# Kernel optimization log

Measured on AMD Instinct MI355X. Metric: run time of the kernel, lower is better.

Reference implementation:

```python
"""Interleaved hybrid decoder trunk: RWKV-7 time mixing and DeepSeek-style sparse attention
(lightning indexer + top-k gathered MLA/MQA attention with a shared T5 relative bias), each
followed by a causal depthwise-conv gated FFN, with DeepNorm post-LayerNorm residuals.

Input  x: (BATCH, SEQ, D_MODEL) float32.
Output   : (BATCH, SEQ, D_MODEL).
Layer i uses mixer (i mod 2): even layers RWKV-7, odd layers DSA. All mixing is causal.
"""
import math
import jax, jax.numpy as jnp
from jax import lax

D_MODEL = 1024
BATCH = 32
SEQ = 2048
DEPTH = 4

N_MIXERS = 2
RWKV_HEAD = 64
RWKV_HEADS = D_MODEL // RWKV_HEAD
DECAY_LORA = 64
AAA_LORA = 64
MV_LORA = 32
GATE_LORA = 160
GN_EPS = 64e-5
N_RWKV_BRANCHES = 6
ATT_HEADS = 16
QK_HEAD = 64
V_HEAD = 64
Q_LORA = 256
KV_LORA = 128
IDX_HEADS = 8
IDX_DIM = 64
TOPK_MAX = 256
Q_BLOCK = 128
DSA_IN = Q_LORA + KV_LORA + IDX_DIM + IDX_HEADS
REL_BUCKETS = 32
REL_MAX_DIST = 128
D_FF = 2816
CONV_W = 3
DN_ALPHA = (2 * DEPTH) ** 0.25
DN_BETA = (8 * DEPTH) ** -0.25
LN_EPS = 1e-5


def layer_norm(x, g, b, eps=LN_EPS):
    xf = x.astype(jnp.float32)
    mu = xf.mean(-1, keepdims=True)
    var = jnp.square(xf - mu).mean(-1, keepdims=True)
    return ((xf - mu) * lax.rsqrt(var + eps) * g + b).astype(x.dtype)


def rms_norm(x, g, eps=1e-6):
    xf = x.astype(jnp.float32)
    return (xf * lax.rsqrt(jnp.square(xf).mean(-1, keepdims=True) + eps) * g).astype(x.dtype)


def token_shift(x):
    return jnp.pad(x, ((0, 0), (1, 0), (0, 0)))[:, :-1]


def t5_bucket(dist):
    n = jnp.maximum(dist, 0)
    max_exact = REL_BUCKETS // 2
    nf = jnp.maximum(n, 1).astype(jnp.float32)
    large = max_exact + (jnp.log(nf / max_exact) / math.log(REL_MAX_DIST / max_exact)
                         * (REL_BUCKETS - max_exact)).astype(jnp.int32)
    large = jnp.minimum(large, REL_BUCKETS - 1)
    return jnp.where(n < max_exact, n, large)


def _wkv7_step(state, inp):
    r_t, w_t, k_t, v_t, a_t, b_t = inp
    sa = jnp.einsum('bhvk,bhk->bhv', state, a_t)
    state = (state * w_t[:, :, None, :] + sa[..., None] * b_t[:, :, None, :]
             + v_t[..., None] * k_t[:, :, None, :])
    y = jnp.einsum('bhvk,bhk->bhv', state, r_t)
    return state, y


def rwkv7_time_mix(x, v_first, vres, mix, w_rkv, w0, w1, w2, a0, a1, a2, g1, g2,
                   k_k, k_a, r_k, lnx_g, lnx_b, w_o):
    B, S, D = x.shape
    H, N = RWKV_HEADS, RWKV_HEAD
    f32 = jnp.float32
    xx = token_shift(x) - x
    xm = x[None] + xx[None] * mix[:, None, None, :]
    r, k, v = jnp.einsum('nbsd,nde->nbse', xm[:3], w_rkv)
    xv, xw, xa, xg = xm[2], xm[3], xm[4], xm[5]
    w_log = -jax.nn.softplus(-(w0 + jnp.tanh(xw @ w1) @ w2)) - 0.5
    decay = jnp.exp(-jnp.exp(w_log.astype(f32)))
    if vres is None:
        v_first = v
    else:
        v0, v1, v2 = vres
        v = v + (v_first - v) * jax.nn.sigmoid(v0 + (xv @ v1) @ v2)
    a = jax.nn.sigmoid(a0 + (xa @ a1) @ a2)
    g = jax.nn.sigmoid(xg @ g1) @ g2
    heads = lambda t: t.reshape(B, S, H, N)
    kk = heads(k * k_k).astype(f32)
    kk = kk / jnp.maximum(jnp.sqrt(jnp.sum(kk * kk, -1, keepdims=True)), 1e-12)
    k = k * (1 + (a - 1) * k_a)
    rh, kh, vh, ah = heads(r), heads(k), heads(v), heads(a)
    tm = lambda t: jnp.moveaxis(t.astype(f32), 1, 0)
    xs = (tm(rh), tm(heads(decay)), tm(kh), tm(vh), tm(-kk), tm(kk * ah.astype(f32)))
    state0 = jnp.zeros((B, H, N, N), f32)
    _, y = lax.scan(_wkv7_step, state0, xs)
    y = jnp.moveaxis(y, 0, 1)
    mu = y.mean(-1, keepdims=True)
    var = jnp.square(y - mu).mean(-1, keepdims=True)
    y = ((y - mu) * lax.rsqrt(var + GN_EPS)).reshape(B, S, D) * lnx_g + lnx_b
    bonus = jnp.sum(rh * kh * r_k, -1, keepdims=True) * vh
    y = (y.astype(x.dtype) + bonus.reshape(B, S, D)) * g
    return y @ w_o, v_first


def dsa_attention(x, w_in, q_norm_g, kv_norm_g, w_uq, w_uk, w_uv, w_qidx, kidx_g, kidx_b,
                  rel_bias, w_o):
    B, S, D = x.shape
    H = ATT_HEADS
    topk = min(TOPK_MAX, S // 4)
    h = x @ w_in
    c_q, c_kv, k_idx, w_idx = jnp.split(
        h, [Q_LORA, Q_LORA + KV_LORA, Q_LORA + KV_LORA + IDX_DIM], axis=-1)
    c_q = rms_norm(c_q, q_norm_g)
    c_kv = rms_norm(c_kv, kv_norm_g)
    q = (c_q @ w_uq).reshape(B, S, H, QK_HEAD)
    q_idx = (c_q @ w_qidx).reshape(B, S, IDX_HEADS, IDX_DIM)
    k_idx = layer_norm(k_idx, kidx_g, kidx_b)
    w_idx = w_idx * (IDX_HEADS ** -0.5 * IDX_DIM ** -0.5)
    nb = S // Q_BLOCK
    blk = lambda t: jnp.swapaxes(t.reshape((B, nb, Q_BLOCK) + t.shape[2:]), 0, 1)
    starts = jnp.arange(nb, dtype=jnp.int32) * Q_BLOCK
    key_pos = jnp.arange(S, dtype=jnp.int32)
    qk_scale = QK_HEAD ** -0.5

    def block(args):
        q_b, qi_b, wi_b, t0 = args
        t_pos = t0 + jnp.arange(Q_BLOCK, dtype=jnp.int32)
        s_idx = jnp.einsum('bthd,bsd->bths', qi_b, k_idx)
        score = jnp.einsum('bths,bth->bts', jax.nn.relu(s_idx), wi_b).astype(jnp.float32)
        causal = key_pos[None, :] <= t_pos[:, None]
        score = jnp.where(causal[None], score, -jnp.inf)
        _, sel = lax.top_k(score, topk)
        kv_sel = jax.vmap(lambda c, i: c[i])(c_kv, sel)
        q_abs = jnp.einsum('bthd,hdc->bthc', q_b, w_uk)
        logits = jnp.einsum('bthc,btkc->bhtk', q_abs, kv_sel).astype(jnp.float32) * qk_scale
        dist = t_pos[None, :, None] - sel
        bias = rel_bias[t5_bucket(dist)].astype(jnp.float32)
        logits = logits + jnp.moveaxis(bias, -1, 1)
        logits = jnp.where((dist >= 0)[:, None], logits, -jnp.inf)
        p = jax.nn.softmax(logits, axis=-1).astype(x.dtype)
        o_lat = jnp.einsum('bhtk,btkc->bthc', p, kv_sel)
        o = jnp.einsum('bthc,hcv->bthv', o_lat, w_uv)
        return o.reshape(B, Q_BLOCK, H * V_HEAD)

    o = lax.map(block, (blk(q), blk(q_idx), blk(w_idx), starts))
    o = jnp.swapaxes(o, 0, 1).reshape(B, S, H * V_HEAD)
    return o @ w_o


def conv_ffn(x, w_up, conv_w, conv_b, w_down):
    S = x.shape[1]
    u = x @ w_up
    up = jnp.pad(u, ((0, 0), (CONV_W - 1, 0), (0, 0)))
    u = sum(up[:, j:j + S] * conv_w[j] for j in range(CONV_W)) + conv_b
    gate, val = jnp.split(u, 2, axis=-1)
    return (jax.nn.silu(gate) * val) @ w_down


def setup_inputs(seed: int = 0) -> dict:
    key = jax.random.key(seed)
    ks = iter(jax.random.split(key, 64))
    f32 = jnp.float32
    n = lambda shape, scale: scale * jax.random.normal(next(ks), shape, f32)
    D, H, N = D_MODEL, RWKV_HEADS, RWKV_HEAD
    n_rwkv = (DEPTH + 1) // 2
    n_dsa = DEPTH // 2
    n_vres = max(n_rwkv - 1, 0)
    return {
        "x": n((BATCH, SEQ, D), 1.0),
        "ln_g": 1.0 + n((DEPTH, 2, D), 0.02),
        "ln_b": n((DEPTH, 2, D), 0.02),
        "rwkv_mix": jax.random.uniform(next(ks), (n_rwkv, N_RWKV_BRANCHES, D), f32),
        "rwkv_w_rkv": n((n_rwkv, 3, D, D), D ** -0.5),
        "rwkv_w0": -1.5 + n((n_rwkv, D), 1.0),
        "rwkv_w1": n((n_rwkv, D, DECAY_LORA), D ** -0.5),
        "rwkv_w2": n((n_rwkv, DECAY_LORA, D), 0.5 * DECAY_LORA ** -0.5),
        "rwkv_a0": n((n_rwkv, D), 0.1),
        "rwkv_a1": n((n_rwkv, D, AAA_LORA), D ** -0.5),
        "rwkv_a2": n((n_rwkv, AAA_LORA, D), 0.5 * AAA_LORA ** -0.5),
        "rwkv_v0": n((n_vres, D), 0.1),
        "rwkv_v1": n((n_vres, D, MV_LORA), D ** -0.5),
        "rwkv_v2": n((n_vres, MV_LORA, D), 0.5 * MV_LORA ** -0.5),
        "rwkv_g1": n((n_rwkv, D, GATE_LORA), D ** -0.5),
        "rwkv_g2": n((n_rwkv, GATE_LORA, D), GATE_LORA ** -0.5),
        "rwkv_k_k": 0.85 + n((n_rwkv, D), 0.05),
        "rwkv_k_a": 1.0 + n((n_rwkv, D), 0.05),
        "rwkv_r_k": n((n_rwkv, H, N), 0.1),
        "rwkv_lnx_g": 1.0 + n((n_rwkv, D), 0.02),
        "rwkv_lnx_b": n((n_rwkv, D), 0.02),
        "rwkv_w_o": n((n_rwkv, D, D), DN_BETA * D ** -0.5),
        "dsa_w_in": n((n_dsa, D, DSA_IN), D ** -0.5),
        "dsa_q_norm_g": 1.0 + n((n_dsa, Q_LORA), 0.02),
        "dsa_kv_norm_g": 1.0 + n((n_dsa, KV_LORA), 0.02),
        "dsa_w_uq": n((n_dsa, Q_LORA, ATT_HEADS * QK_HEAD), Q_LORA ** -0.5),
        "dsa_w_uk": n((n_dsa, ATT_HEADS, QK_HEAD, KV_LORA), KV_LORA ** -0.5),
        "dsa_w_uv": n((n_dsa, ATT_HEADS, KV_LORA, V_HEAD), KV_LORA ** -0.5),
        "dsa_w_qidx": n((n_dsa, Q_LORA, IDX_HEADS * IDX_DIM), Q_LORA ** -0.5),
        "dsa_kidx_g": 1.0 + n((n_dsa, IDX_DIM), 0.02),
        "dsa_kidx_b": n((n_dsa, IDX_DIM), 0.02),
        "dsa_w_o": n((n_dsa, ATT_HEADS * V_HEAD, D), DN_BETA * (ATT_HEADS * V_HEAD) ** -0.5),
        "rel_bias": n((REL_BUCKETS, ATT_HEADS), 0.5),
        "ffn_w_up": n((DEPTH, D, 2 * D_FF), D ** -0.5),
        "ffn_conv_w": n((DEPTH, CONV_W, 2 * D_FF), CONV_W ** -0.5),
        "ffn_conv_b": n((DEPTH, 2 * D_FF), 0.02),
        "ffn_w_down": n((DEPTH, D_FF, D), DN_BETA * D_FF ** -0.5),
    }


def reference(x, ln_g, ln_b, rwkv_mix, rwkv_w_rkv, rwkv_w0, rwkv_w1, rwkv_w2, rwkv_a0, rwkv_a1,
              rwkv_a2, rwkv_v0, rwkv_v1, rwkv_v2, rwkv_g1, rwkv_g2, rwkv_k_k, rwkv_k_a, rwkv_r_k,
              rwkv_lnx_g, rwkv_lnx_b, rwkv_w_o, dsa_w_in, dsa_q_norm_g, dsa_kv_norm_g, dsa_w_uq,
              dsa_w_uk, dsa_w_uv, dsa_w_qidx, dsa_kidx_g, dsa_kidx_b, dsa_w_o, rel_bias,
              ffn_w_up, ffn_conv_w, ffn_conv_b, ffn_w_down):
    v_first = None
    for i in range(DEPTH):
        j = i // N_MIXERS
        if i % N_MIXERS == 0:
            vres = None if j == 0 else (rwkv_v0[j - 1], rwkv_v1[j - 1], rwkv_v2[j - 1])
            h, v_first = rwkv7_time_mix(
                x, v_first, vres, rwkv_mix[j], rwkv_w_rkv[j], rwkv_w0[j], rwkv_w1[j], rwkv_w2[j],
                rwkv_a0[j], rwkv_a1[j], rwkv_a2[j], rwkv_g1[j], rwkv_g2[j], rwkv_k_k[j],
                rwkv_k_a[j], rwkv_r_k[j], rwkv_lnx_g[j], rwkv_lnx_b[j], rwkv_w_o[j])
        else:
            h = dsa_attention(
                x, dsa_w_in[j], dsa_q_norm_g[j], dsa_kv_norm_g[j], dsa_w_uq[j], dsa_w_uk[j],
                dsa_w_uv[j], dsa_w_qidx[j], dsa_kidx_g[j], dsa_kidx_b[j], rel_bias, dsa_w_o[j])
        x = layer_norm(DN_ALPHA * x + h, ln_g[i, 0], ln_b[i, 0])
        f = conv_ffn(x, ffn_w_up[i], ffn_conv_w[i], ffn_conv_b[i], ffn_w_down[i])
        x = layer_norm(DN_ALPHA * x + f, ln_g[i, 1], ln_b[i, 1])
    return x
```

## Files before the change

kernel.hip:

```cpp
#include <hip/hip_runtime.h>
#include <hip/hip_cooperative_groups.h>
#include <cstdio>
namespace cg = cooperative_groups;

constexpr int EXTRA_SYNC = 0;
#ifndef SINGLE_LAUNCH
#define SINGLE_LAUNCH 1
#endif

#define LAS __attribute__((address_space(3)))
typedef _Float16 h16;
typedef _Float16 h16x8 __attribute__((ext_vector_type(8)));
typedef _Float16 h16x4 __attribute__((ext_vector_type(4)));
typedef _Float16 h16x2 __attribute__((ext_vector_type(2)));
typedef float f32x4 __attribute__((ext_vector_type(4)));
typedef float f32x2 __attribute__((ext_vector_type(2)));
typedef unsigned u32x4 __attribute__((ext_vector_type(4)));
typedef unsigned u32x2 __attribute__((ext_vector_type(2)));

constexpr int DM = 1024, SEQ = 2048, NBATCH = 32, MTOK = NBATCH * SEQ;
constexpr int DFF = 2816;
constexpr size_t MiB = (size_t)1 << 20;
constexpr float DN_ALPHA = 1.6817928305074290f;
constexpr int LDS_BYTES = 147456;
// ... 668 lines not shown
                const float mu = red16((y4[0] + y4[1]) + (y4[2] + y4[3])) * (1.0f / 64.0f);
                float q = 0.f;
#pragma unroll
                for (int i = 0; i < 4; ++i) { const float d = y4[i] - mu; q += d * d; }
                const float rstd = rsqrtf(red16(q) * (1.0f / 64.0f) + 64e-5f);
                const float bon = BON[tp];
                float o[4];
#pragma unroll
                for (int i = 0; i < 4; ++i) o[i] = ((y4[i] - mu) * rstd * c_lg[i] + c_lb[i] + bon * v4[i]) * g4[i];
                u32x2 w; w.x = pk2(o[0], o[1]); w.y = pk2(o[2], o[3]);
                *(u32x2*)(y16 + ((size_t)(b * 2048 + ch * 16 + tp)) * 1024 + col) = w;
            }
        }
        __syncthreads();
    }
}

__device__ __forceinline__ void dsa_norm_phase(const Params& p, int j, unsigned char* smem) {
    const int tid = opaque_tid();
    const int lane = tid & 63, wave = tid >> 6;
    const float* hin = (const float*)(p.ws + D_HIN);
    h16* cq = (h16*)(p.ws + D_CQ); h16* ckv = (h16*)(p.ws + D_CKV); h16* ckvt = (h16*)(p.ws + D_CKVT); h16* kidx = (h16*)(p.ws + D_KIDX);
    float* widx = (float*)(p.ws + D_WIDX);
    const f32x4 gq = *(const f32x4*)(p.in[23] + j * 256 + lane * 4);
    const f32x2 gkv = *(const f32x2*)(p.in[24] + j * 128 + lane * 2);
    const float gi = p.in[29][j * 64 + lane], bi = p.in[30][j * 64 + lane];
    h16* wl = (h16*)(smem + wave * 2048);
    for (int grp = blockIdx.x * 8 + wave; grp < MTOK / 8; grp += gridDim.x * 8) {
        const int r0 = grp * 8;
        for (int i = 0; i < 8; ++i) {
            const int row = r0 + i;
            const float* hp = hin + (size_t)row * 512;
            const f32x4 vq = *(const f32x4*)(hp + lane * 4);
            const f32x2 vk = *(const f32x2*)(hp + 256 + lane * 2);
            const float vi = hp[384 + lane];
            float ssq = wave_sum(vq[0] * vq[0] + vq[1] * vq[1] + vq[2] * vq[2] + vq[3] * vq[3]);
            const float rq = rsqrtf(ssq * (1.0f / 256.0f) + 1e-6f);
            u32x2 w; w.x = pk2(vq[0] * rq * gq[0], vq[1] * rq * gq[1]); w.y = pk2(vq[2] * rq * gq[2], vq[3] * rq * gq[3]);
            *(u32x2*)(cq + (size_t)row * 256 + lane * 4) = w;
            float ssk = wave_sum(vk[0] * vk[0] + vk[1] * vk[1]);
            const float rk = rsqrtf(ssk * (1.0f / 128.0f) + 1e-6f);
            const unsigned wk = pk2(vk[0] * rk * gkv[0], vk[1] * rk * gkv[1]);
            *(unsigned*)(ckv + (size_t)row * 128 + lane * 2) = wk;
            const float mu = wave_sum(vi) * (1.0f / 64.0f);
            const float dv = vi - mu;
            const float var = wave_sum(dv * dv) * (1.0f / 64.0f);
            kidx[(size_t)row * 64 + lane] = (h16)(dv * rsqrtf(var + 1e-5f) * gi + bi);
            if (lane < 8) widx[(size_t)row * 8 + lane] = hp[448 + lane] * 0.044194173824159216f;
        }
    }
}

constexpr int ROWP = 2052;
__device__ __forceinline__ unsigned fkey(float x) {
    if (x == 0.0f) x = 0.0f;
    const unsigned u = __float_as_uint(x);
    return (u & 0x80000000u) ? ~u : (u | 0x80000000u);
}
__device__ __forceinline__ void dsa_index_phase(const Params& p, unsigned char* smem) {
    const int tid = opaque_tid(), wave = tid >> 6, lane = tid & 63, r = lane & 15, q = lane >> 4;
    float* SC = (float*)smem;
    const h16* qidx = (const h16*)(p.ws + D_QIDX);
    const h16* kidx = (const h16*)(p.ws + D_KIDX);
    const float* widx = (const float*)(p.ws + D_WIDX);
    unsigned short* selout = (unsigned short*)(p.ws + D_MASK);
    for (int qi = blockIdx.x, it = 0; qi < MTOK / 16; qi += gridDim.x, ++it) {
        const int qt = (it & 1) ? ((qi & ~127) | (127 - (qi & 127))) : qi;
        const int row0 = qt * 16, b = row0 >> 11, t0 = row0 & 2047;
        const int nkt = (t0 >> 4) + 1;
        {
            h16x8 qf[8][2]; float wq[8];
#pragma unroll
            for (int h = 0; h < 8; ++h) {
#pragma unroll
                for (int kk = 0; kk < 2; ++kk) qf[h][kk] = *(const h16x8*)(qidx + (size_t)(row0 + r) * 512 + h * 64 + kk * 32 + q * 8);
                wq[h] = widx[(size_t)(row0 + r) * 8 + h];
            }
            for (int kt = wave; kt < nkt; kt += 16) {
                const bool two = (kt + 8 < nkt);
                const int s0 = kt * 16, s1 = two ? s0 + 128 : s0;
                const h16* kp = kidx + (size_t)(b * 2048 + s0 + r) * 64 + q * 8;
                const h16* kp1 = kidx + (size_t)(b * 2048 + s1 + r) * 64 + q * 8;
                const h16x8 k0 = *(const h16x8*)kp, k1 = *(const h16x8*)(kp + 32), k2 = *(const h16x8*)kp1, k3 = *(const h16x8*)(kp1 + 32);
                f32x4 sc = {0.f, 0.f, 0.f, 0.f}, sd = {0.f, 0.f, 0.f, 0.f};
#pragma unroll
                for (int h = 0; h < 8; ++h) {
                    f32x4 acc = {0.f, 0.f, 0.f, 0.f}, acd = {0.f, 0.f, 0.f, 0.f};
                    acc = __builtin_amdgcn_mfma_f32_16x16x32_f16(k0, qf[h][0], acc, 0, 0, 0);
                    acd = __builtin_amdgcn_mfma_f32_16x16x32_f16(k2, qf[h][0], acd, 0, 0, 0);
                    acc = __builtin_amdgcn_mfma_f32_16x16x32_f16(k1, qf[h][1], acc, 0, 0, 0);
                    acd = __builtin_amdgcn_mfma_f32_16x16x32_f16(k3, qf[h][1], acd, 0, 0, 0);
#pragma unroll
                    for (int jj = 0; jj < 4; ++jj) { sc[jj] += fmaxf(acc[jj], 0.f) * wq[h]; sd[jj] += fmaxf(acd[jj], 0.f) * wq[h]; }
                }
                *(f32x4*)(SC + r * ROWP + s0 + q * 4) = sc;
                if (two) *(f32x4*)(SC + r * ROWP + s1 + q * 4) = sd;
            }
        }
        __syncthreads();
        for (int qq = 0; qq < 2; ++qq) {
            const int ql = wave * 2 + qq, t = t0 + ql;
            const float* srow = SC + ql * ROWP;
            const int ni = (t >> 6) + 1;
            unsigned u[32];
#pragma unroll
            for (int i = 0; i < 32; ++i) {
                u[i] = 0u;
                if (i < ni) { const int s = i * 64 + lane; if (s <= t) u[i] = fkey(srow[s]); }
            }
            unsigned short* selrow = selout + (size_t)(row0 + ql) * 256;
            if (t < 256) {
#pragma unroll
                for (int i = 0; i < 4; ++i) { const int pp = i * 64 + lane; selrow[pp] = (unsigned short)(pp <= t ? pp : 0xFFFF); }
            } else {
                unsigned* H = (unsigned*)(smem + 16 * ROWP * 4) + wave * 256;
                unsigned prefix = 0u; int need = 256;
#pragma unroll 1
                for (int pass = 0; pass < 4; ++pass) {
                    const int shift = 24 - 8 * pass;
                    const unsigned hmask = pass == 0 ? 0u : (0xFFFFFFFFu << (shift + 8));
                    *(u32x4*)(H + lane * 4) = (u32x4){0u, 0u, 0u, 0u};
                    asm volatile("s_waitcnt lgkmcnt(0)" ::: "memory");
#pragma unroll
                    for (int i = 0; i < 32; ++i) if (i < ni) { const unsigned uu = u[i]; if (uu != 0u && (uu & hmask) == prefix) atomicAdd(H + ((uu >> shift) & 255u), 1u); }
                    asm volatile("s_waitcnt lgkmcnt(0)" ::: "memory");
                    const u32x4 hv = *(const u32x4*)(H + lane * 4);
                    const int tot = (int)(hv.x + hv.y + hv.z + hv.w);
                    int rs = tot;
                    rs += __builtin_amdgcn_update_dpp(0, rs, 0xB1, 0xF, 0xF, true);
                    rs += __builtin_amdgcn_update_dpp(0, rs, 0x4E, 0xF, 0xF, true);
                    rs += __builtin_amdgcn_update_dpp(0, rs, 0x141, 0xF, 0xF, true);
                    rs += __builtin_amdgcn_update_dpp(0, rs, 0x140, 0xF, 0xF, true);
                    int rowsel = 3, above = 0;
                    {
                        const int r3 = __builtin_amdgcn_readlane(rs, 48), r2 = __builtin_amdgcn_readlane(rs, 32), r1 = __builtin_amdgcn_readlane(rs, 16);
                        if (need > r3) { above = r3; rowsel = 2; if (need > above + r2) { above += r2; rowsel = 1; if (need > above + r1) { above += r1; rowsel = 0; } } }
                    }
                    int lsel = rowsel * 16;
                    for (int k = 15; k >= 0; --k) {
                        const int cl = __builtin_amdgcn_readlane(tot, rowsel * 16 + k);
                        if (need <= above + cl) { lsel = rowsel * 16 + k; break; }
                        above += cl;
                    }
                    const int b3 = __builtin_amdgcn_readlane((int)hv.w, lsel), b2 = __builtin_amdgcn_readlane((int)hv.z, lsel), b1 = __builtin_amdgcn_readlane((int)hv.y, lsel);
                    int bsel = 3;
                    if (need > above + b3) { above += b3; bsel = 2; if (need > above + b2) { above += b2; bsel = 1; if (need > above + b1) { above += b1; bsel = 0; } } }
                    prefix |= (unsigned)(lsel * 4 + bsel) << shift;
                    need -= above;
                }
                const unsigned T = prefix;
                int running = 0, outpos = 0;
                const unsigned long long lt = (lane == 0) ? 0ull : (~0ull >> (64 - lane));
#pragma unroll
                for (int i = 0; i < 32; ++i) {
                    if (i < ni) {
                        const unsigned long long eq = __ballot(u[i] == T);
                        const int rank = running + __popcll(eq & lt);
                        const bool sel = u[i] > T || (u[i] == T && rank < need);
                        const unsigned long long sm = __ballot(sel);
                        running += __popcll(eq);
                        if (sel) selrow[outpos + __popcll(sm & lt)] = (unsigned short)(i * 64 + lane);
                        outpos += __popcll(sm);
                    }
                }
            }
        }
        __syncthreads();
    }
}

__device__ __forceinline__ float xmax_16_32(float x) {
    const unsigned u = __builtin_bit_cast(unsigned, x);
    auto r = __builtin_amdgcn_permlane16_swap(u, u, false, false);
    float m = fmaxf(__builtin_bit_cast(float, (unsigned)r[0]), __builtin_bit_cast(float, (unsigned)r[1]));
    const unsigned u2 = __builtin_bit_cast(unsigned, m);
    auto r2 = __builtin_amdgcn_permlane32_swap(u2, u2, false, false);
    return fmaxf(__builtin_bit_cast(float, (unsigned)r2[0]), __builtin_bit_cast(float, (unsigned)r2[1]));
}
__device__ __forceinline__ float xsum_16_32(float x) {
    const unsigned u = __builtin_bit_cast(unsigned, x);
    auto r = __builtin_amdgcn_permlane16_swap(u, u, false, false);
    float m = __builtin_bit_cast(float, (unsigned)r[0]) + __builtin_bit_cast(float, (unsigned)r[1]);
    const unsigned u2 = __builtin_bit_cast(unsigned, m);
    auto r2 = __builtin_amdgcn_permlane32_swap(u2, u2, false, false);
    return __builtin_bit_cast(float, (unsigned)r2[0]) + __builtin_bit_cast(float, (unsigned)r2[1]);
}
typedef __fp16 fp16x4_t __attribute__((__vector_size__(4 * sizeof(__fp16))));
__device__ __forceinline__ unsigned off_b(unsigned row, unsigned ch) { return 256u * row + 16u * (ch ^ (((row & 3) << 2) | ((row >> 2) & 3))); }
constexpr int SA_TILE = 8192, SA_BL = 8 * 2 * SA_TILE;
static_assert(SA_BL + 16 * 132 * 4 <= LDS_BYTES, "sparse attention LDS");
__device__ __forceinline__ void dsa_attn_phase(const Params& p, int j, unsigned char* smem) {
    const int tid = opaque_tid(), wave = tid >> 6, lane = tid & 63, r = lane & 15, q = lane >> 4;
    float* BL = (float*)(smem + SA_BL);
    for (int idx = tid; idx < 16 * 129; idx += 512) {
        const int h = idx / 129, d = idx % 129;
        int bk = d;
        if (d >= 16) { bk = 16 + (int)(logf((float)d * (1.0f / 16.0f)) / 2.0794415416798357f * 16.0f); bk = bk > 31 ? 31 : bk; }
        BL[h * 132 + d] = p.in[32][bk * 16 + h] * 1.4426950408889634f;
    }
    __syncthreads();
    const h16* qabs = (const h16*)(p.ws + D_QABS);
    const h16* ckv = (const h16*)(p.ws + D_CKV);
    const unsigned short* sel = (const unsigned short*)(p.ws + D_MASK);
    h16* olatA = (h16*)(p.ws + D_HIN);
    h16* olatB = (h16*)p.out + (size_t)MTOK * 1024;
    unsigned char* tile0 = smem + wave * (2 * SA_TILE);
    const float NINF = -__builtin_inff();
    unsigned wofs[8], kofs[2][4], vofs[8][2];
#pragma unroll
    for (int i = 0; i < 8; ++i) wofs[i] = off_b(8 * q + i, r);
#pragma unroll
    for (int tt = 0; tt < 2; ++tt)
#pragma unroll
        for (int kk = 0; kk < 4; ++kk) kofs[tt][kk] = off_b(8 * (r >> 2) + 4 * tt + (r & 3), 4 * kk + q);
#pragma unroll
    for (int c = 0; c < 8; ++c)
#pragma unroll
        for (int t2 = 0; t2 < 2; ++t2) vofs[c][t2] = off_b(8 * q + 4 * t2 + (r >> 2), 2 * c + ((lane & 3) >> 1)) + 8 * (lane & 1);
    for (int row = blockIdx.x * 8 + wave; row < MTOK; row += gridDim.x * 8) {
        const int b = row >> 11, t = row & 2047;
        const int nvalid = t + 1 < 256 ? t + 1 : 256, ng = (nvalid + 31) >> 5;
        const h16* kg = ckv + (size_t)(b * 2048) * 128;
        const unsigned short* srow = sel + (size_t)row * 256;
        h16x8 qf[4];
#pragma unroll
        for (int kk = 0; kk < 4; ++kk) qf[kk] = *(const h16x8*)(qabs + (size_t)row * 2048 + r * 128 + kk * 32 + q * 8);
        f32x4 O[8];
#pragma unroll
        for (int dt = 0; dt < 8; ++dt) O[dt] = (f32x4){0.f, 0.f, 0.f, 0.f};
        float mrun = NINF, lrun = 0.f;
        u32x4 selv = *(const u32x4*)(srow + 8 * q);
        u32x4 gr[8];
#pragma unroll
        for (int i = 0; i < 8; ++i) {
            unsigned sidx = (selv[i >> 1] >> ((i & 1) * 16)) & 0xFFFFu; sidx = sidx == 0xFFFFu ? 0u : sidx;
            gr[i] = *(const u32x4*)(kg + (size_t)sidx * 128 + r * 8);
        }
        for (int g = 0; g < ng; ++g) {
            unsigned char* tile = tile0 + (g & 1) * SA_TILE;
            const u32x4 selc = selv;
#pragma unroll
            for (int i = 0; i < 8; ++i) *(u32x4*)(tile + wofs[i]) = gr[i];
            if (g + 1 < ng) {
                selv = *(const u32x4*)(srow + (g + 1) * 32 + 8 * q);
#pragma unroll
                for (int i = 0; i < 8; ++i) {
                    unsigned sidx = (selv[i >> 1] >> ((i & 1) * 16)) & 0xFFFFu; sidx = sidx == 0xFFFFu ? 0u : sidx;
                    gr[i] = *(const u32x4*)(kg + (size_t)sidx * 128 + r * 8);
                }
            }
            asm volatile("s_waitcnt lgkmcnt(0)" ::: "memory");
            f32x4 sc[2];
#pragma unroll
            for (int tt = 0; tt < 2; ++tt) {
                f32x4 acc = {0.f, 0.f, 0.f, 0.f};
#pragma unroll
                for (int kk = 0; kk < 4; ++kk) {
                    const h16x8 kf = *(const h16x8*)(tile + kofs[tt][kk]);
                    acc = __builtin_amdgcn_mfma_f32_16x16x32_f16(kf, qf[kk], acc, 0, 0, 0);
                }
                sc[tt] = acc;
            }
            float x[8]; float mx = NINF;
#pragma unroll
            for (int i = 0; i < 8; ++i) {
                const unsigned sidx = (selc[i >> 1] >> ((i & 1) * 16)) & 0xFFFFu;
                int dist = t - (int)sidx; dist = dist < 0 ? 0 : (dist > 128 ? 128 : dist);
                const float v = sc[i >> 2][i & 3] + BL[r * 132 + dist];
                const float xv = (sidx != 0xFFFFu) ? v : NINF;
                x[i] = xv; mx = fmaxf(mx, xv);
            }
            mx = xmax_16_32(mx);
            const float mnew = fmaxf(mrun, mx);
            const float mref = (mnew == NINF) ? 0.f : mnew;
            const float alpha = __builtin_amdgcn_exp2f(mrun - mref);
            mrun = mnew;
            float ps = 0.f; h16x8 pf;
#pragma unroll
            for (int i = 0; i < 8; ++i) { const float pv = __builtin_amdgcn_exp2f(x[i] - mref); ps += pv; pf[i] = (h16)pv; }
            lrun = lrun * alpha + ps;
#pragma unroll
            for (int dt = 0; dt < 8; ++dt) {
                const fp16x4_t lo = __builtin_amdgcn_ds_read_tr16_b64_v4f16((LAS fp16x4_t*)(tile + vofs[dt][0]));
                const fp16x4_t hi = __builtin_amdgcn_ds_read_tr16_b64_v4f16((LAS fp16x4_t*)(tile + vofs[dt][1]));
                const h16x4 l4 = __builtin_bit_cast(h16x4, lo), h4 = __builtin_bit_cast(h16x4, hi);
                const h16x8 vf = {l4[0], l4[1], l4[2], l4[3], h4[0], h4[1], h4[2], h4[3]};
                O[dt] *= alpha;
                O[dt] = __builtin_amdgcn_mfma_f32_16x16x32_f16(vf, pf, O[dt], 0, 0, 0);
            }
        }
        const float inv = 1.0f / xsum_16_32(lrun);
        h16* op = (row < MTOK / 2 ? olatA + (size_t)row * 2048 : olatB + (size_t)(row - MTOK / 2) * 2048) + r * 128 + q * 4;
#pragma unroll
        for (int dt = 0; dt < 8; ++dt) {
            u32x2 w; w.x = pk2(O[dt][0] * inv, O[dt][1] * inv); w.y = pk2(O[dt][2] * inv, O[dt][3] * inv);
            *(u32x2*)(op + dt * 16) = w;
        }
        asm volatile("s_waitcnt lgkmcnt(0)" ::: "memory");
    }
    __syncthreads();
}

constexpr size_t OFF_BAR = 951 * MiB;
__device__ __forceinline__ void grid_bar(unsigned* ctr, unsigned& target, unsigned nblk) {
    asm volatile("s_waitcnt vmcnt(0) lgkmcnt(0)" ::: "memory");
    __syncthreads();
    target += nblk;
    if (threadIdx.x == 0) {
        __builtin_amdgcn_fence(__ATOMIC_RELEASE, "agent");
        asm volatile("s_waitcnt vmcnt(0)" ::: "memory");
        __hip_atomic_fetch_add(ctr, 1u, __ATOMIC_RELAXED, __HIP_MEMORY_SCOPE_AGENT);
        while (__hip_atomic_load(ctr, __ATOMIC_RELAXED, __HIP_MEMORY_SCOPE_AGENT) < target) __builtin_amdgcn_s_sleep(1);
        __builtin_amdgcn_fence(__ATOMIC_ACQUIRE, "agent");
        asm volatile("s_waitcnt vmcnt(0)" ::: "memory");
    }
    __syncthreads();
}

__global__ void __launch_bounds__(512) mega_fwd(Params p) {
    extern __shared__ __attribute__((aligned(16))) unsigned char smem[];
    cg::grid_group grid = cg::this_grid();
    unsigned char* ws = p.ws;
    h16* x16 = (h16*)(ws + OFF_X16);
    unsigned* barctr = (unsigned*)(ws + OFF_BAR);
    unsigned bar_target = 0u;
    for (int ph = p.ph_lo; ph < p.ph_hi; ++ph) {
        const unsigned e = p.prog[ph];
        const int kind = e & 15, L = (e >> 4) & 3, sub = (e >> 6) & 1, j = L >> 1;
        const int nrep = 1 + (int)(e >> 7);
        for (int rep = 0; rep < nrep; ++rep) {
        if (rep) grid_bar(barctr, bar_target, gridDim.x);
        const bool isgemm = (kind == K_R1 || kind == K_R2 || kind == K_R4 || kind == K_F1 || kind == K_F3 || kind == K_D1 || kind == K_D3 || kind == K_D6);
        if (isgemm) {
            const int ngemm = (kind == K_R1) ? 2 : 1;
            for (int gi = 0; gi < ngemm; ++gi) {
            pg8::Gemm g; pg8::Epi E;
            g.M = MTOK; g.N = 1024; g.K = 1024; g.lda = 1024; g.amode = 0; g.pm0 = 0; g.A = x16; g.A2 = x16; g.Bt = x16;
            E.mode = E_RESID; E.pm0 = 0; E.j = j; E.pnoff = 0; E.fin = (L == 3 && kind == K_F3) ? 1 : 0; E.ws = ws; E.out = p.out; E.bias0 = p.in[5] + j * 1024; E.bias1 = p.in[8] + j * 1024; E.bias2 = p.in[11];
            if (kind == K_R1) {
                E.mode = E_RPROJ;
                if (gi == 0) { g.A = (const h16*)p.out; g.A2 = (const h16*)(ws + R_G16); g.Bt = w_rwkv_big(ws, j); g.N = 3072; g.amode = 2; }
                else { g.Bt = w_rwkv_l1(ws, j); g.N = 512; g.K = 2048; g.amode = 1; E.pnoff = 12; }
            } else if (kind == K_R2) {
                g.A = (const h16*)(ws + R_HACT); g.Bt = w_rwkv_l2(ws, j); g.N = (j == 0) ? 3072 : 4096; g.K = 384; g.lda = 384; E.mode = E_LORA2;
            } else if (kind == K_R4) {
                g.A = (const h16*)(ws + (j == 0 ? R_V16 : OFF_VF)); g.Bt = w_rwkv_o(ws, j);
            } else if (kind == K_F1) {
                g.Bt = w_ffn_up(ws, L); g.M = MTOK / 2; g.N = 5632; g.amode = 1; g.pm0 = sub * 128; E.mode = E_ST16;
            } else if (kind == K_F3) {
                g.A = (const h16*)(ws + F_ACT); g.Bt = w_ffn_dn(ws, L); g.M = MTOK / 2; g.K = 2816; g.lda = 2816; E.pm0 = sub * 128;
            } else if (kind == K_D1) {
                g.Bt = w_dsa_in(ws, j); g.N = 512; g.amode = 1; E.mode = E_ST32;
            } else if (kind == K_D3) {
                g.A = (const h16*)(ws + D_CQ); g.Bt = w_dsa_q(ws, j); g.N = 2560; g.K = 256; g.lda = 256; E.mode = E_QPROJ;
            } else {
                g.A = (const h16*)(ws + D_HIN); g.A2 = (const h16*)p.out + (size_t)MTOK * 1024; g.Bt = (const h16*)(ws + OFF_WOV) + (size_t)j * 2097152; g.K = 2048; g.lda = 2048; g.amode = 3;
            }
            pg8::StaticOrder S; S.init(g.M, g.N, (int)gridDim.x, (int)blockIdx.x);
#ifndef NO_GEMM
            pg8::gemm_phase((LAS unsigned char*)smem, g, S, E);
#endif
            }
        } else if (kind == K_PREP) {
#ifndef NO_PREP
            prep_phase(p, smem);
#endif
        } else if (kind == K_R0) {
            mix_phase(p, j);
        } else if (kind == K_R3) {
#ifndef NO_SCAN
            scan_phase(p, j, smem);
#endif
        } else if (kind == K_LN) {
#ifndef NO_LN
            ln_phase(p, p.in[1] + (L * 2 + sub) * 1024, p.in[2] + (L * 2 + sub) * 1024, L == 3 && sub == 1);
#endif
        } else if (kind == K_F2) {
#ifndef NO_CONV
            conv_phase(p, L);
#endif
        } else if (kind == K_D2) {
#ifndef NO_NORM
            dsa_norm_phase(p, j, smem);
#endif
        } else if (kind == K_D4) {
#ifndef NO_INDEX
            dsa_index_phase(p, smem);
#endif
        } else if (kind == K_D5) {
#ifndef NO_ATTN
            dsa_attn_phase(p, j, smem);
#endif
        }
        }
        if (ph + 1 < p.ph_hi) { if (ph == p.ph_lo) grid.sync(); else grid_bar(barctr, bar_target, gridDim.x); for (int xs = 0; xs < EXTRA_SYNC; ++xs) grid_bar(barctr, bar_target, gridDim.x); }
    }
}

extern "C" void kernel_launch(void* const* d_in, const int* in_sizes, int n_in, void* d_out, int out_size, void* d_ws, size_t ws_size, hipStream_t stream) {
    static int grid_blocks = 0;
    if (grid_blocks == 0) {
        if (n_in != 37 || ws_size < WS_NEED || out_size != MTOK * DM) { fprintf(stderr, "kernel_launch: unexpected problem (n_in %d ws %zu out %d)\n", n_in, ws_size, out_size); grid_blocks = -1; return; }
        int dev = 0, cus = 0, per_cu = 0;
        hipGetDevice(&dev);
        hipDeviceGetAttribute(&cus, hipDeviceAttributeMultiprocessorCount, dev);
        if (hipFuncSetAttribute((const void*)mega_fwd, hipFuncAttributeMaxDynamicSharedMemorySize, LDS_BYTES) != hipSuccess) { fprintf(stderr, "kernel_launch: hipFuncSetAttribute failed\n"); grid_blocks = -1; return; }
        hipOccupancyMaxActiveBlocksPerMultiprocessor(&per_cu, (const void*)mega_fwd, 512, LDS_BYTES);
        if (per_cu < 1) { fprintf(stderr, "kernel_launch: occupancy query says %d blocks/CU\n", per_cu); per_cu = 1; }
        (void)hipGetLastError();
        grid_blocks = cus * per_cu;
        fprintf(stderr, "kernel_launch: grid %d (cus %d x %d)\n", grid_blocks, cus, per_cu);
    }
    if (grid_blocks < 0) return;
    Params p{};
    for (int i = 0; i < 37; ++i) p.in[i] = (const float*)d_in[i];
    p.ws = (unsigned char*)d_ws; p.out = (float*)d_out;
    int np = 0;
    constexpr unsigned PROBE_MASK = 0u;
    auto add = [&](int kind, int L, int sub) { p.prog[np++] = (unsigned char)(kind | (L << 4) | (sub << 6) | ((((PROBE_MASK >> kind) & 1u) && !(kind == K_LN && L == 3 && sub == 1)) ? 128 : 0)); };
    add(K_PREP, 0, 0);
    for (int L = 0; L < 4; ++L) {
        if ((L & 1) == 0) { add(K_R0, L, 0); add(K_R1, L, 0); add(K_R2, L, 0); add(K_R3, L, 0); add(K_R4, L, 0); }
        else { add(K_D1, L, 0); add(K_D2, L, 0); add(K_D3, L, 0); add(K_D4, L, 0); add(K_D5, L, 0); add(K_D6, L, 0); }
        add(K_LN, L, 0);
        for (int c = 0; c < 2; ++c) { add(K_F1, L, c); add(K_F2, L, c); add(K_F3, L, c); }
        add(K_LN, L, 1);
    }
#if SINGLE_LAUNCH
    if (hipMemsetAsync((unsigned char*)d_ws + OFF_BAR, 0, 256, stream) != hipSuccess) { fprintf(stderr, "kernel_launch: memset failed\n"); return; }
    p.ph_lo = 0; p.ph_hi = np;
    void* args[] = {&p};
    hipError_t e = hipLaunchCooperativeKernel((const void*)mega_fwd, dim3(grid_blocks), dim3(512), args, LDS_BYTES, stream);
    if (e != hipSuccess) fprintf(stderr, "cooperative launch failed: %s (grid %d)\n", hipGetErrorString(e), grid_blocks);
#else
    for (int ph = 0; ph < np; ++ph) {
        p.ph_lo = ph; p.ph_hi = ph + 1;
        hipLaunchKernelGGL(mega_fwd, dim3(grid_blocks), dim3(512), LDS_BYTES, stream, p);
    }
#endif
}
```

Measured before the change: 15.92 ms.

## Replace flat grid barrier with hierarchical per-XCD two-level barrier

Replaces the single global atomic counter grid barrier with a two-level barrier. Blocks first arrive on a per-XCD counter, and only the last arriver on each XCD touches a top-level counter and generation word. Waiters spin on their XCD's generation word. The goal is to cut contention and cross-die atomic traffic at each of the many phase barriers in the persistent megakernel. In exchange it adds setup counting of blocks per XCD, stores that state in LDS, and adds spin timeouts that could break correctness if they trigger.

```diff
diff --git a/kernel.hip b/kernel.hip
--- a/kernel.hip
+++ b/kernel.hip
@@ -994,17 +994,63 @@
 }
 
 constexpr size_t OFF_BAR = 951 * MiB;
-__device__ __forceinline__ void grid_bar(unsigned* ctr, unsigned& target, unsigned nblk) {
-    asm volatile("s_waitcnt vmcnt(0) lgkmcnt(0)" ::: "memory");
+#define XB_TMO      128
+#define XB_XCNT(j)  (256  + 64 * (j))
+#define XB_XSUB(j)  (1280 + 64 * (j))
+#define XB_XGEN(j)  (2304 + 64 * (j))
+#define XB_TOP      3328
+#define XB_TOPGEN   3392
+#define XCD_BAR_WORDS 3456
+#define XB_SPIN_CAP (1u << 22)
+__device__ __forceinline__ unsigned xb_ld(unsigned* p)              { return __hip_atomic_load(p, __ATOMIC_RELAXED, __HIP_MEMORY_SCOPE_AGENT); }
+__device__ __forceinline__ unsigned xb_add(unsigned* p, unsigned v) { return __hip_atomic_fetch_add(p, v, __ATOMIC_RELAXED, __HIP_MEMORY_SCOPE_AGENT); }
+__device__ __forceinline__ unsigned xb_xcc_id() { return (unsigned)__builtin_amdgcn_s_getreg((3 << 11) | 20) & 0xFu; }
+#define XB_SPIN(cond, bar) do { unsigned _sp = 0; while (cond) { __builtin_amdgcn_s_sleep(1); \
+    if ((++_sp & 255u) == 0u) { if (xb_ld(&(bar)[XB_TMO])) break; if (_sp > XB_SPIN_CAP) { atomicAdd(&(bar)[XB_TMO], 1u); break; } } } } while (0)
+struct XcdBarrier { unsigned* bar; unsigned x; volatile LAS unsigned* st; };
+__device__ __forceinline__ XcdBarrier xcd_barrier_post(unsigned* bar, volatile LAS unsigned* st) {
+    XcdBarrier b; b.bar = bar; b.x = xb_xcc_id(); b.st = st;
+    if (threadIdx.x == 0) (void)xb_add(&bar[XB_XCNT(b.x)], 1u);
+    return b;
+}
+__device__ __forceinline__ void xcd_barrier_complete(unsigned* bar, unsigned x, unsigned& nloc, unsigned& nx) {
+    const unsigned G = gridDim.x * gridDim.y * gridDim.z;
+    unsigned sum, cnt, mine, sp = 0u;
+    for (;;) {
+        sum = 0u; cnt = 0u; mine = 0u;
+#pragma unroll
+        for (unsigned jx = 0; jx < 16; ++jx) { const unsigned c = xb_ld(&bar[XB_XCNT(jx)]); sum += c; cnt += (c > 0u) ? 1u : 0u; mine = (jx == x) ? c : mine; }
+        if (sum == G) break;
+        __builtin_amdgcn_s_sleep(1);
+        if ((++sp & 255u) == 0u) { if (xb_ld(&bar[XB_TMO])) break; if (sp > XB_SPIN_CAP) { atomicAdd(&bar[XB_TMO], 1u); break; } }
+    }
+    nloc = mine > 0u ? mine : 1u; nx = cnt > 0u ? cnt : 1u;
+}
+__device__ __forceinline__ void xcd_barrier(const XcdBarrier& b) {
+    asm volatile("s_waitcnt vmcnt(0)" ::: "memory");
     __syncthreads();
-    target += nblk;
     if (threadIdx.x == 0) {
-        __builtin_amdgcn_fence(__ATOMIC_RELEASE, "agent");
-        asm volatile("s_waitcnt vmcnt(0)" ::: "memory");
-        __hip_atomic_fetch_add(ctr, 1u, __ATOMIC_RELAXED, __HIP_MEMORY_SCOPE_AGENT);
-        while (__hip_atomic_load(ctr, __ATOMIC_RELAXED, __HIP_MEMORY_SCOPE_AGENT) < target) __builtin_amdgcn_s_sleep(1);
-        __builtin_amdgcn_fence(__ATOMIC_ACQUIRE, "agent");
-        asm volatile("s_waitcnt vmcnt(0)" ::: "memory");
+        unsigned* bar = b.bar;
+        __builtin_amdgcn_s_waitcnt(0);
+        unsigned nloc = b.st[0], nx = b.st[1];
+        if (nloc == 0u) { xcd_barrier_complete(bar, b.x, nloc, nx); b.st[0] = nloc; b.st[1] = nx; }
+        const unsigned old = xb_add(&bar[XB_XSUB(b.x)], 1u);
+        const unsigned gen = old / nloc;
+        if (old + 1u == (gen + 1u) * nloc) {
+            __builtin_amdgcn_fence(__ATOMIC_RELEASE, "agent");
+            asm volatile("s_waitcnt vmcnt(0)" ::: "memory");
+            const unsigned og = xb_add(&bar[XB_TOP], 1u);
+            const unsigned tg = og / nx;
+            if (og + 1u == (tg + 1u) * nx) xb_add(&bar[XB_TOPGEN], 1u);
+            else XB_SPIN(xb_ld(&bar[XB_TOPGEN]) == tg, bar);
+            __builtin_amdgcn_fence(__ATOMIC_ACQUIRE, "agent");
+            xb_add(&bar[XB_XGEN(b.x)], 1u);
+            asm volatile("s_waitcnt vmcnt(0)" ::: "memory");
+        } else {
+            XB_SPIN(xb_ld(&bar[XB_XGEN(b.x)]) == gen, bar);
+            __builtin_amdgcn_fence(__ATOMIC_ACQUIRE, "agent");
+            asm volatile("s_waitcnt vmcnt(0)" ::: "memory");
+        }
     }
     __syncthreads();
 }
@@ -1014,14 +1060,16 @@
     cg::grid_group grid = cg::this_grid();
     unsigned char* ws = p.ws;
     h16* x16 = (h16*)(ws + OFF_X16);
-    unsigned* barctr = (unsigned*)(ws + OFF_BAR);
-    unsigned bar_target = 0u;
+    volatile LAS unsigned* xbst = (volatile LAS unsigned*)(smem + LDS_BYTES - 16);
+    if (threadIdx.x == 0) { xbst[0] = 0u; xbst[1] = 0u; }
+    __syncthreads();
+    const XcdBarrier xbar = xcd_barrier_post((unsigned*)(ws + OFF_BAR), xbst);
     for (int ph = p.ph_lo; ph < p.ph_hi; ++ph) {
         const unsigned e = p.prog[ph];
         const int kind = e & 15, L = (e >> 4) & 3, sub = (e >> 6) & 1, j = L >> 1;
         const int nrep = 1 + (int)(e >> 7);
         for (int rep = 0; rep < nrep; ++rep) {
-        if (rep) grid_bar(barctr, bar_target, gridDim.x);
+        if (rep) xcd_barrier(xbar);
         const bool isgemm = (kind == K_R1 || kind == K_R2 || kind == K_R4 || kind == K_F1 || kind == K_F3 || kind == K_D1 || kind == K_D3 || kind == K_D6);
         if (isgemm) {
             const int ngemm = (kind == K_R1) ? 2 : 1;
@@ -1085,7 +1133,7 @@
 #endif
         }
         }
-        if (ph + 1 < p.ph_hi) { if (ph == p.ph_lo) grid.sync(); else grid_bar(barctr, bar_target, gridDim.x); for (int xs = 0; xs < EXTRA_SYNC; ++xs) grid_bar(barctr, bar_target, gridDim.x); }
+        if (ph + 1 < p.ph_hi) { if (ph == p.ph_lo) grid.sync(); else xcd_barrier(xbar); for (int xs = 0; xs < EXTRA_SYNC; ++xs) xcd_barrier(xbar); }
     }
 }
 
@@ -1119,7 +1167,7 @@
         add(K_LN, L, 1);
     }
 #if SINGLE_LAUNCH
-    if (hipMemsetAsync((unsigned char*)d_ws + OFF_BAR, 0, 256, stream) != hipSuccess) { fprintf(stderr, "kernel_launch: memset failed\n"); return; }
+    if (hipMemsetAsync((unsigned char*)d_ws + OFF_BAR, 0, XCD_BAR_WORDS * 4, stream) != hipSuccess) { fprintf(stderr, "kernel_launch: memset failed\n"); return; }
     p.ph_lo = 0; p.ph_hi = np;
     void* args[] = {&p};
     hipError_t e = hipLaunchCooperativeKernel((const void*)mega_fwd, dim3(grid_blocks), dim3(512), args, LDS_BYTES, stream);
```

Result: faster. 15.38 ms (-3.4%).
